# Kernel tuning notes

Hardware: AMD Instinct MI355X
Metric: run time of the kernel (lower is better)

The kernel has to match this reference:

```python
"""Hybrid gated parallel-mixer decoder block (causal), DEPTH layers plus final RMSNorm.

Inputs:
  x         (BATCH, SEQ, D_MODEL)  residual stream
  c         (BATCH, D_MODEL)       per-sequence conditioning vector
  norm_g    (DEPTH, D_MODEL)       pre-norm gains
  w_ada     (DEPTH, D_MODEL, 3*D_MODEL), b_ada (DEPTH, 3*D_MODEL)  adaLN shift/scale/gate
  w_in      (DEPTH, D_MODEL, IN_WIDTH)   single combined input projection
  pool_w    (DEPTH, POOL_GROUPS, PGW, PGW)  per-group linear maps of the pooling mixer
  pool_scale(DEPTH, POOL_WIDTH)      per-channel scale of the pooling mixer
  w_attn_br (DEPTH, ATTN_WIDTH, D_MODEL)  attention branch -> D_MODEL
  w_pool_br (DEPTH, POOL_WIDTH, D_MODEL)  pooling branch -> D_MODEL
  w_out     (DEPTH, D_MODEL, D_MODEL)     output projection of the merged branches
  rel_bias  (NUM_BUCKETS, N_ATTN_HEADS)   T5 relative-position bias, shared by all layers
  final_g   (D_MODEL,)                    final RMSNorm gain
Output: (BATCH, SEQ, D_MODEL)
"""
import math
import jax, jax.numpy as jnp
from jax import lax

D_MODEL = 1024
BATCH = 8
SEQ = 4096
DEPTH = 1

HEAD_DIM = 64
HEADS_PER_GROUP = 8
ATTN_GROUPS = ((128, 1), (512, 4), (2048, 16))
N_GROUPS = len(ATTN_GROUPS)
N_ATTN_HEADS = N_GROUPS * HEADS_PER_GROUP
ATTN_WIDTH = HEADS_PER_GROUP * HEAD_DIM
QKV_WIDTH = N_GROUPS * 3 * ATTN_WIDTH
BLOCK = 128
POOL_WINDOWS = (2, 4, 8, 16)
POOL_GROUPS = len(POOL_WINDOWS)
POOL_WIDTH = D_MODEL // 2
PGW = POOL_WIDTH // POOL_GROUPS
NUM_BUCKETS = 32
MAX_DISTANCE = 2048
EPS = 1e-6
SPLIT_POINTS = (QKV_WIDTH,
                QKV_WIDTH + ATTN_WIDTH,
                QKV_WIDTH + ATTN_WIDTH + POOL_WIDTH,
                QKV_WIDTH + ATTN_WIDTH + 2 * POOL_WIDTH,
                QKV_WIDTH + ATTN_WIDTH + 2 * POOL_WIDTH + D_MODEL)
IN_WIDTH = QKV_WIDTH + ATTN_WIDTH + 2 * POOL_WIDTH + 2 * D_MODEL


def rmsnorm(x, g):
    xf = x.astype(jnp.float32)
    y = xf * lax.rsqrt(jnp.mean(xf * xf, axis=-1, keepdims=True) + EPS)
    return (y * g.astype(jnp.float32)).astype(x.dtype)


def t5_bucket(n):
    """Causal T5 bucket of a non-negative token distance n (int32)."""
    max_exact = NUM_BUCKETS // 2
    nf = jnp.maximum(n, 1).astype(jnp.float32)
    large = max_exact + (jnp.log(nf / max_exact) / math.log(MAX_DISTANCE / max_exact)
                         * (NUM_BUCKETS - max_exact)).astype(jnp.int32)
    large = jnp.minimum(large, NUM_BUCKETS - 1)
    return jnp.where(n < max_exact, n, large)


def to_sub(t, dil):
    """[B, S, ...] -> [B*dil, S//dil, ...]; subsequence r holds positions l*dil + r."""
    B, S = t.shape[:2]
    L = S // dil
    t = t.reshape((B, L, dil) + t.shape[2:])
    t = jnp.moveaxis(t, 2, 1)
    return t.reshape((B * dil, L) + t.shape[3:])


def from_sub(t, B, dil):
    """[B*dil, L, ...] -> [B, L*dil, ...] (inverse of to_sub)."""
    L = t.shape[1]
    t = t.reshape((B, dil, L) + t.shape[2:])
    t = jnp.moveaxis(t, 1, 2)
    return t.reshape((B, L * dil) + t.shape[3:])


def dilated_window_attention(q, k, v, dil, n_back, bias_g):
    """Causal dilated sliding-window attention for one head group.
    q,k,v: [B, S, H, Dh]; query t attends keys t - j*dil, j = 0..n_back.
    Returns output [B, S, H, Dh] (f32) and log softmax-denominator [B, S, H] (f32)."""
    B, S, H, Dh = q.shape
    L = S // dil
    nb = -(-L // BLOCK)
    pad = nb * BLOCK - L
    Bd = B * dil

    def sub(t):
        return jnp.pad(to_sub(t, dil), ((0, 0), (0, pad), (0, 0), (0, 0)))

    def band(t):
        tp = jnp.pad(t, ((0, 0), (BLOCK, 0), (0, 0), (0, 0)))
        prev = tp[:, :-BLOCK].reshape(Bd, nb, BLOCK, H, Dh)
        cur = t.reshape(Bd, nb, BLOCK, H, Dh)
        return jnp.concatenate([prev, cur], axis=2)

    qb = sub(q).reshape(Bd, nb, BLOCK, H, Dh)
    kb = band(sub(k))
    vb = band(sub(v))

    i = jnp.arange(BLOCK)[:, None]
    j = jnp.arange(2 * BLOCK)[None, :]
    dist = BLOCK + i - j
    band_ok = (dist >= 0) & (dist <= n_back)
    key_ok = (jnp.arange(nb)[:, None, None] * BLOCK - BLOCK + j[None]) >= 0
    mask = band_ok[None] & key_ok
    bucket = t5_bucket(jnp.clip(dist, 0, n_back) * dil)
    bias = jnp.transpose(bias_g[bucket].astype(jnp.float32), (2, 0, 1))

    logits = jnp.einsum('znqhd,znkhd->znhqk', qb, kb).astype(jnp.float32) * (HEAD_DIM ** -0.5)
    logits = jnp.where(mask[None, :, None], logits + bias[None, None], -jnp.inf)
    m = jnp.max(logits, axis=-1, keepdims=True)
    p = jnp.exp(logits - m)
    denom = jnp.sum(p, axis=-1)
    o = jnp.einsum('znhqk,znkhd->znqhd', p.astype(vb.dtype), vb).astype(jnp.float32)
    o = o / jnp.moveaxis(denom, 2, 3)[..., None]
    lse = jnp.moveaxis(m[..., 0] + jnp.log(denom), 2, 3)

    o = o.reshape(Bd, nb * BLOCK, H, Dh)[:, :L]
    lse = lse.reshape(Bd, nb * BLOCK, H)[:, :L]
    return from_sub(o, B, dil), from_sub(lse, B, dil)


def multiscale_pool(u):
    """Causal PoolFormer token mixer: per channel group, trailing mean over window w minus token.
    u: [B, S, POOL_WIDTH] -> f32 [B, S, POOL_WIDTH]."""
    B, S, C = u.shape
    uf = u.astype(jnp.float32)
    csp = jnp.pad(jnp.cumsum(uf, axis=1), ((0, 0), (1, 0), (0, 0)))
    t = jnp.arange(S)
    outs = []
    for g, win in enumerate(POOL_WINDOWS):
        cg = csp[:, :, g * PGW:(g + 1) * PGW]
        lo = jnp.maximum(t + 1 - win, 0)
        s = cg[:, 1:] - cg[:, lo]
        cnt = jnp.minimum(t + 1, win).astype(jnp.float32)
        outs.append(s / cnt[None, :, None])
    return jnp.concatenate(outs, axis=-1) - uf


def setup_inputs(seed: int = 0) -> dict:
    key = jax.random.key(seed)
    ks = jax.random.split(key, 14)
    f32 = jnp.float32
    nrm = lambda k, shape, s: (jax.random.normal(k, shape, f32) * s).astype(f32)
    return {
        "x": nrm(ks[0], (BATCH, SEQ, D_MODEL), 1.0),
        "c": nrm(ks[1], (BATCH, D_MODEL), 1.0),
        "norm_g": 1.0 + nrm(ks[2], (DEPTH, D_MODEL), 0.05),
        "w_ada": nrm(ks[3], (DEPTH, D_MODEL, 3 * D_MODEL), 0.5 * D_MODEL ** -0.5),
        "b_ada": nrm(ks[4], (DEPTH, 3 * D_MODEL), 0.01),
        "w_in": nrm(ks[5], (DEPTH, D_MODEL, IN_WIDTH), D_MODEL ** -0.5),
        "pool_w": nrm(ks[6], (DEPTH, POOL_GROUPS, PGW, PGW), PGW ** -0.5),
        "pool_scale": 1.0 + nrm(ks[7], (DEPTH, POOL_WIDTH), 0.1),
        "w_attn_br": nrm(ks[8], (DEPTH, ATTN_WIDTH, D_MODEL), ATTN_WIDTH ** -0.5),
        "w_pool_br": nrm(ks[9], (DEPTH, POOL_WIDTH, D_MODEL), POOL_WIDTH ** -0.5),
        "w_out": nrm(ks[10], (DEPTH, D_MODEL, D_MODEL), D_MODEL ** -0.5),
        "rel_bias": nrm(ks[11], (NUM_BUCKETS, N_ATTN_HEADS), 0.5),
        "final_g": 1.0 + nrm(ks[12], (D_MODEL,), 0.05),
    }


def reference(x, c, norm_g, w_ada, b_ada, w_in, pool_w, pool_scale, w_attn_br, w_pool_br, w_out, rel_bias, final_g):
    B, S, D = x.shape
    for l in range(DEPTH):
        mod = c @ w_ada[l] + b_ada[l]
        shift, scale, gate = jnp.split(mod, 3, axis=-1)
        h = rmsnorm(x, norm_g[l]) * (1.0 + scale[:, None]) + shift[:, None]

        proj = h @ w_in[l]
        qkv, z_attn, u_pool, z_pool, g_attn, g_pool = jnp.split(proj, SPLIT_POINTS, axis=-1)
        qkv = qkv.reshape(B, S, N_GROUPS, 3, HEADS_PER_GROUP, HEAD_DIM)

        outs, lses = [], []
        for gi, (win, dil) in enumerate(ATTN_GROUPS):
            bias_g = rel_bias[:, gi * HEADS_PER_GROUP:(gi + 1) * HEADS_PER_GROUP]
            o, lse = dilated_window_attention(qkv[:, :, gi, 0], qkv[:, :, gi, 1], qkv[:, :, gi, 2],
                                              dil, win // dil, bias_g)
            outs.append(o)
            lses.append(lse)
        wts = jax.nn.softmax(jnp.stack(lses, axis=0), axis=0)
        attn = jnp.sum(wts[..., None] * jnp.stack(outs, axis=0), axis=0)
        attn = attn.reshape(B, S, ATTN_WIDTH).astype(x.dtype)
        y_attn = (attn * jax.nn.silu(z_attn)) @ w_attn_br[l]

        pooled = multiscale_pool(u_pool).reshape(B, S, POOL_GROUPS, PGW)
        mixed = jnp.einsum('bsgc,gce->bsge', pooled, pool_w[l].astype(jnp.float32))
        mixed = (mixed.reshape(B, S, POOL_WIDTH) * pool_scale[l]).astype(x.dtype)
        y_pool = (mixed * jax.nn.silu(z_pool)) @ w_pool_br[l]

        merged = jax.nn.sigmoid(g_attn) * y_attn + jax.nn.sigmoid(g_pool) * y_pool
        x = x + gate[:, None] * (merged @ w_out[l])
    return rmsnorm(x, final_g)
```

## Files before the change

### kernel.hip

```cpp
#include <hip/hip_runtime.h>
#include <cstdio>
#include <cstdint>

#ifndef PROBE_DUP
#define PROBE_DUP 0
#endif
#ifndef PROBE_SUB
#define PROBE_SUB 1
#endif
#ifndef MK_N_LAUNCHES
#define MK_N_LAUNCHES 1
#endif

constexpr int BATCH = 8, SEQ = 4096, DM = 1024, NTOK = BATCH * SEQ;
constexpr int INW = 8192, NMAIN = 6656, NVT = 1536;
constexpr float EPS = 1e-6f;
constexpr float LOG2E = 1.4426950408889634f;
constexpr float QSCALE = 0.125f * LOG2E;
constexpr float NEG_BIG = -1e30f;

namespace pg8 {
#define PG8_LAS __attribute__((address_space(3)))
typedef unsigned short bf16_t;
typedef short bf16x8 __attribute__((ext_vector_type(8)));
typedef float f32x4 __attribute__((ext_vector_type(4)));
typedef unsigned u32x4 __attribute__((ext_vector_type(4)));
constexpr int BM = 256, BK = 64, HALF = 128, HTB = HALF * BK * 2, STAGE_BYTES = 8 * HTB, NXCD = 8, WGM = 8;

__host__ __device__ __forceinline__ int lds_byte(int r, int c) { const int st = (r >> 4) * 2 + (c >> 5), rr = r & 15, cc = c & 31, ob = rr * 64 + cc * 2; return st * 1024 + (ob ^ (((ob >> 9) & 1) << 5)); }
__host__ __device__ __forceinline__ void stage_rc(int b, int& R, int& C) { const int st = b / 1024, sb = b % 1024, swz = sb ^ (((sb >> 9) & 1) << 5); R = (st >> 1) * 16 + swz / 64; C = (st & 1) * 32 + (swz % 64) / 2; }
__host__ __device__ __forceinline__ int perm32(int rho) { const int n = rho >> 4, i = rho & 15; return 8 * (i >> 2) + 4 * n + (i & 3); }
__host__ __device__ __forceinline__ int tau16(int k) { return ((k & 4) << 1) | ((k & 8) >> 1) | (k & 3); }
template <int BMODE> __host__ __device__ __forceinline__ int bmap(int Rb) {
    if (BMODE == 1) return 16 * (Rb >> 4) + tau16(Rb & 15);
    if (BMODE == 4) { const int blkh = Rb >> 4, lbl = blkh >> 2, r = blkh & 3; return (16 * lbl + tau16(Rb & 15)) * 4 + r; }
    if (BMODE == 16) return tau16(Rb & 15) * 16 + (Rb >> 4);
    return Rb;
}

struct Unit { int pm, pn; };
struct Gemm { const bf16_t* A; const bf16_t* Bt; int M, N, K; };

struct StaticOrder {
    int nM, nN, nwg, G, c;
    __host__ __device__ void init(int M, int N, int G_, int c_) { nM = M / BM; nN = N / BM; nwg = nM * nN; G = G_; c = c_; }
    __host__ __device__ bool next(int i, Unit& u) const {
        const long L = (long)i * G + c; if (L >= nwg) return false;
        int wgid = (int)L; { const int q = nwg / NXCD, r = nwg % NXCD, xcd = wgid % NXCD, off = wgid / NXCD; wgid = (xcd < r ? xcd * (q + 1) : r * (q + 1) + (xcd - r) * q) + off; }
        const int nig = WGM * nN, gid = wgid / nig, fm = gid * WGM, gsz = (nM - fm) < WGM ? (nM - fm) : WGM;
        u.pm = fm + ((wgid % nig) % gsz); u.pn = (wgid % nig) / gsz; return true;
    }
    __device__ __forceinline__ void a_ready(const Unit&) const {}
    __device__ __forceinline__ void done(const Unit&) const {}
};

__device__ __forceinline__ unsigned cvt_pk_bf16(float lo, float hi) { unsigned r; asm volatile("s_nop 1\n\tv_cvt_pk_bf16_f32 %0, %1, %2" : "=v"(r) : "v"(lo), "v"(hi)); return r; }
__device__ __forceinline__ float bf_lo(unsigned w) { return __uint_as_float(w << 16); }
__device__ __forceinline__ float bf_hi(unsigned w) { return __uint_as_float(w & 0xffff0000u); }
__device__ __forceinline__ float sigm(float v) { return __builtin_amdgcn_rcpf(1.f + __builtin_amdgcn_exp2f(-LOG2E * v)); }


constexpr size_t ABUF = (size_t)NTOK * 512;
struct EpiProj {
    static constexpr bool PERM = true, AFTER_DRAIN = false;
    bf16_t* act; bf16_t* sg;
    __device__ __forceinline__ void operator()(const f32x4 (&acc)[2][2][4][2], const Unit& u, int wr, int wc, int fr, int fq) const {
        const int pn = u.pn;
        if (pn < 12) {
            const int g = pn >> 2, type = (pn >> 1) & 1, sh = 2 * g, NB = 128 >> sh; char* base = (char*)(act + (size_t)(g * 3 + type) * ABUF);
            const float sc = type == 0 ? QSCALE : 1.f;
            const int b = u.pm >> 4, tt0 = (u.pm & 15) * 256 + wr * 64 + fr;
            const int dkhi = ((wc & 1) * 2 + (fq >> 1)) * 1024 + (fq & 1) * 512;
#pragma unroll
            for (int ai = 0; ai < 2; ++ai)
#pragma unroll
                for (int m = 0; m < 4; ++m) { const int tt = tt0 + ai * HALF + m * 16, r = tt & ((1 << sh) - 1), l = tt >> sh;
                    const int blk0 = (b * 8) * 128 + r * NB + (l >> 5); const int inb = dkhi + (l & 31) * 16;
#pragma unroll
                    for (int bj = 0; bj < 2; ++bj) { const int h = (pn & 1) * 4 + bj * 2 + (wc >> 1);
                        const f32x4 v0 = acc[ai][bj][m][0] * sc, v1 = acc[ai][bj][m][1] * sc;
                        u32x4 w; w.x = cvt_pk_bf16(v0[0], v0[1]); w.y = cvt_pk_bf16(v0[2], v0[3]); w.z = cvt_pk_bf16(v1[0], v1[1]); w.w = cvt_pk_bf16(v1[2], v1[3]);
                        *(u32x4*)(base + ((size_t)(blk0 + h * 128) << 12) + inb) = w; } }
            return;
        }
        if (pn < 18) {
            const int j = (pn - 12) >> 1; bf16_t* base = act + (size_t)9 * ABUF + (j == 1 ? 2 * ABUF : (j == 2 ? ABUF : 0));
            const int row0 = u.pm * BM + wr * 64 + fr;
#pragma unroll
            for (int ai = 0; ai < 2; ++ai)
#pragma unroll
                for (int m = 0; m < 4; ++m) { const int tok = row0 + ai * HALF + m * 16;
#pragma unroll
                    for (int bj = 0; bj < 2; ++bj) { const int c8 = (pn & 1) * 32 + bj * 16 + wc * 4 + fq; f32x4 v0 = acc[ai][bj][m][0], v1 = acc[ai][bj][m][1];
                        if (j != 1) {
#pragma unroll
                            for (int e = 0; e < 4; ++e) { v0[e] = v0[e] * sigm(v0[e]); v1[e] = v1[e] * sigm(v1[e]); } }
                        u32x4 w; w.x = cvt_pk_bf16(v0[0], v0[1]); w.y = cvt_pk_bf16(v0[2], v0[3]); w.z = cvt_pk_bf16(v1[0], v1[1]); w.w = cvt_pk_bf16(v1[2], v1[3]);
                        *(u32x4*)(base + ((size_t)c8 * NTOK + tok) * 8) = w; } }
            return;
        }
        bf16_t* base; int ldc, colt, mode;
        { const int j = (pn - 18) >> 2; base = sg + (size_t)j * ((size_t)NTOK * 1024); ldc = 1024; colt = ((pn - 18) & 3) * 256; mode = 3; }
        const int row0 = u.pm * BM + wr * 64 + fr, col0 = colt + wc * 32 + 8 * fq;
#pragma unroll
        for (int ai = 0; ai < 2; ++ai)
#pragma unroll
            for (int m = 0; m < 4; ++m) { bf16_t* rowp = base + (size_t)(row0 + ai * HALF + m * 16) * ldc + col0;
#pragma unroll
                for (int bj = 0; bj < 2; ++bj) { f32x4 v0 = acc[ai][bj][m][0], v1 = acc[ai][bj][m][1];
                    if (mode == 2) {
#pragma unroll
                        for (int e = 0; e < 4; ++e) { v0[e] = v0[e] * sigm(v0[e]); v1[e] = v1[e] * sigm(v1[e]); } }
                    else if (mode == 3) {
#pragma unroll
                        for (int e = 0; e < 4; ++e) { v0[e] = sigm(v0[e]); v1[e] = sigm(v1[e]); } }
                    u32x4 w; w.x = cvt_pk_bf16(v0[0], v0[1]); w.y = cvt_pk_bf16(v0[2], v0[3]); w.z = cvt_pk_bf16(v1[0], v1[1]); w.w = cvt_pk_bf16(v1[2], v1[3]);
                    *(u32x4*)(rowp + bj * HALF) = w; } }
    }
};
template <int DIL> struct EpiVT {
    static constexpr bool PERM = true, AFTER_DRAIN = false;
    bf16_t* VT;
    __device__ __forceinline__ void operator()(const f32x4 (&acc)[2][2][4][2], const Unit& u, int wr, int wc, int fr, int fq) const {
        const int pn = u.pn, b = pn >> 4;
#pragma unroll
        for (int bj = 0; bj < 2; ++bj) {
            const int blk = bj * 8 + wc * 2 + (fq >> 1), h16 = fq & 1; int vb;
            if (DIL == 1) vb = 16 * (pn & 15) + blk;
            else if (DIL == 4) { const int lbl = blk >> 2, r = blk & 3; vb = r * 64 + 4 * (pn & 15) + lbl; }
            else vb = blk * 16 + (pn & 15);
#pragma unroll
            for (int ai = 0; ai < 2; ++ai) { const int h = u.pm * 4 + ai * 2 + wr;
                bf16_t* bp = VT + ((size_t)((b * 8 + h) * 256 + vb) << 10) + h16 * 8;
#pragma unroll
                for (int m = 0; m < 4; ++m) { const int d = m * 16 + fr;
                    const f32x4 v0 = acc[ai][bj][m][0], v1 = acc[ai][bj][m][1];
                    u32x4 w; w.x = cvt_pk_bf16(v0[0], v0[1]); w.y = cvt_pk_bf16(v0[2], v0[3]); w.z = cvt_pk_bf16(v1[0], v1[1]); w.w = cvt_pk_bf16(v1[2], v1[3]);
                    *(u32x4*)(bp + d * 16) = w; } }
        }
    }
};
struct EpiMix {
    static constexpr bool PERM = true, AFTER_DRAIN = false;
    bf16_t* ZP; const float* pscale; bf16_t* DST;
    __device__ __forceinline__ void operator()(const f32x4 (&acc)[2][2][4][2], const Unit& u, int wr, int wc, int fr, int fq) const {
        const int row0 = u.pm * BM + wr * 64 + fr, col0 = u.pn * BM + wc * 32 + 8 * fq;
        f32x4 sv[2][2];
#pragma unroll
        for (int bj = 0; bj < 2; ++bj)
#pragma unroll
            for (int n = 0; n < 2; ++n) sv[bj][n] = *(const f32x4*)(pscale + col0 + bj * HALF + 4 * n);
#pragma unroll
        for (int ai = 0; ai < 2; ++ai)
#pragma unroll
            for (int m = 0; m < 4; ++m) { bf16_t* rowp = ZP + (size_t)(row0 + ai * HALF + m * 16) * 512 + col0;
#pragma unroll
                for (int bj = 0; bj < 2; ++bj) { const u32x4 z = *(const u32x4*)(rowp + bj * HALF);
                    const f32x4 v0 = acc[ai][bj][m][0] * sv[bj][0], v1 = acc[ai][bj][m][1] * sv[bj][1];
                    u32x4 w; w.x = cvt_pk_bf16(v0[0] * bf_lo(z.x), v0[1] * bf_hi(z.x)); w.y = cvt_pk_bf16(v0[2] * bf_lo(z.y), v0[3] * bf_hi(z.y));
                    w.z = cvt_pk_bf16(v1[0] * bf_lo(z.z), v1[1] * bf_hi(z.z)); w.w = cvt_pk_bf16(v1[2] * bf_lo(z.w), v1[3] * bf_hi(z.w));
                    *(u32x4*)(DST + (rowp - ZP) + bj * HALF) = w; } }
    }
};
template <bool FIRST> struct EpiGate {
    static constexpr bool PERM = true, AFTER_DRAIN = false;
    const bf16_t* gate; const bf16_t* prev; bf16_t* out;
    __device__ __forceinline__ void operator()(const f32x4 (&acc)[2][2][4][2], const Unit& u, int wr, int wc, int fr, int fq) const {
        const int row0 = u.pm * BM + wr * 64 + fr, col0 = u.pn * BM + wc * 32 + 8 * fq;
#pragma unroll
        for (int ai = 0; ai < 2; ++ai)
#pragma unroll
            for (int m = 0; m < 4; ++m) { const size_t off = (size_t)(row0 + ai * HALF + m * 16) * 1024 + col0;
#pragma unroll
                for (int bj = 0; bj < 2; ++bj) { const u32x4 gt = *(const u32x4*)(gate + off + bj * HALF);
                    const f32x4 a0 = acc[ai][bj][m][0], a1 = acc[ai][bj][m][1];
                    float r[8] = {a0[0] * bf_lo(gt.x), a0[1] * bf_hi(gt.x), a0[2] * bf_lo(gt.y), a0[3] * bf_hi(gt.y), a1[0] * bf_lo(gt.z), a1[1] * bf_hi(gt.z), a1[2] * bf_lo(gt.w), a1[3] * bf_hi(gt.w)};
                    if (!FIRST) { const u32x4 p = *(const u32x4*)(prev + off + bj * HALF);
                        r[0] += bf_lo(p.x); r[1] += bf_hi(p.x); r[2] += bf_lo(p.y); r[3] += bf_hi(p.y); r[4] += bf_lo(p.z); r[5] += bf_hi(p.z); r[6] += bf_lo(p.w); r[7] += bf_hi(p.w); }
                    u32x4 w; w.x = cvt_pk_bf16(r[0], r[1]); w.y = cvt_pk_bf16(r[2], r[3]); w.z = cvt_pk_bf16(r[4], r[5]); w.w = cvt_pk_bf16(r[6], r[7]);
                    *(u32x4*)(out + off + bj * HALF) = w; } }
    }
};
struct EpiFinal {
    static constexpr bool PERM = false, AFTER_DRAIN = false;
    const float* x; float* out; const float* gate; float* rowsq;
    __device__ __forceinline__ void operator()(const f32x4 (&acc)[2][2][4][2], const Unit& u, int wr, int wc, int fr, int fq) const {
        const int row0 = u.pm * BM + wr * 64 + fr, col0 = u.pn * BM + wc * 32 + 4 * fq;
        const float* gp = gate + (size_t)((u.pm * BM) / SEQ) * 1024 + col0;
        f32x4 gv[2][2];
#pragma unroll
        for (int bj = 0; bj < 2; ++bj)
#pragma unroll
            for (int n = 0; n < 2; ++n) gv[bj][n] = *(const f32x4*)(gp + bj * HALF + n * 16);
#pragma unroll
        for (int ai = 0; ai < 2; ++ai)
#pragma unroll
            for (int m = 0; m < 4; ++m) { const int row = row0 + ai * HALF + m * 16; const size_t off = (size_t)row * 1024 + col0; float sq = 0.f;
#pragma unroll
                for (int bj = 0; bj < 2; ++bj)
#pragma unroll
                    for (int n = 0; n < 2; ++n) { const f32x4 xv = *(const f32x4*)(x + off + bj * HALF + n * 16); const f32x4 o = xv + gv[bj][n] * acc[ai][bj][m][n];
                        sq += (o[0] * o[0] + o[1] * o[1]) + (o[2] * o[2] + o[3] * o[3]); *(f32x4*)(out + off + bj * HALF + n * 16) = o; }
                sq += __shfl_xor(sq, 16); sq += __shfl_xor(sq, 32);
                if (fq == 0) rowsq[(size_t)row * 16 + u.pn * 4 + wc] = sq; }
    }
};

template <class Epi, class Sched, bool ALIGN_EPI = false, bool SP2 = false, int BMODE = 0, int AMODE = 0>
__device__ __forceinline__ void gemm_phase(PG8_LAS unsigned char* lds, const Gemm g, const Sched& S, const Epi& E) {
    const int tid = threadIdx.x, wid = __builtin_amdgcn_readfirstlane(tid >> 6), lane = tid & 63, wr = wid >> 2, wc = wid & 3, fr = lane & 15, fq = lane >> 4;
    const int K = g.K, nt = K / BK;
    unsigned voffA[2], voffB[2];
#pragma unroll
    for (int i = 0; i < 2; ++i) { int R, C; stage_rc(tid * 16 + i * 8192, R, C); const int Rb = Epi::PERM ? ((R & ~31) + perm32(R & 31)) : R;
        voffA[i] = AMODE == 1 ? (unsigned)((C >> 3) * NTOK + R) * 16u : (unsigned)(R * K + C) * 2u; voffB[i] = (unsigned)(bmap<BMODE>(Rb) * K + C) * 2u; }
    const size_t kstep = (size_t)(BK * 2);
    const size_t kstepA = AMODE == 1 ? (size_t)8 * NTOK * 16 : kstep;
    const size_t hstepB_nat = (size_t)HALF * K * 2;
    const size_t hstep = AMODE == 1 ? (size_t)HALF * 16 : hstepB_nat;
    const size_t hstepB = (BMODE == 16) ? (size_t)8 * K * 2 : hstepB_nat;
    const size_t tstep = 2 * hstep, tstepB = 2 * hstepB_nat;
    const unsigned ldsw = (unsigned)wid * 1024u;
    const int aoff = lds_byte(wr * 64 + fr, fq * 8), boff = lds_byte(wc * 32 + fr, fq * 8);
#define PG8_SA(b, h) (((b) * 2 + (h)) * HTB)
#define PG8_SB(b, h) ((4 + (b) * 2 + (h)) * HTB)
#define PG8_STAGE(bufoff, gbase, voff) do { _Pragma("unroll") for (int _i = 0; _i < 2; ++_i) \
        __builtin_amdgcn_global_load_lds((const unsigned*)((const char*)(gbase) + (voff)[_i]), (PG8_LAS unsigned*)(lds + (bufoff) + ldsw + _i * 8192), 16, 0, 0); } while (0)
#define PG8_LDA(dst, b, h) do { _Pragma("unroll") for (int m = 0; m < 4; ++m) _Pragma("unroll") for (int k = 0; k < 2; ++k) dst[m][k] = *(const PG8_LAS bf16x8*)(lds + PG8_SA(b, h) + aoff + m * 2048 + k * 1024); } while (0)
#define PG8_LDB(dst, b, h) do { _Pragma("unroll") for (int n = 0; n < 2; ++n) _Pragma("unroll") for (int k = 0; k < 2; ++k) dst[n][k] = *(const PG8_LAS bf16x8*)(lds + PG8_SB(b, h) + boff + n * 2048 + k * 1024); } while (0)
#define PG8_MMA(ai, bj, At, Bt) do { __builtin_amdgcn_s_setprio(1); _Pragma("unroll") for (int m = 0; m < 4; ++m) _Pragma("unroll") for (int n = 0; n < 2; ++n) _Pragma("unroll") for (int k = 0; k < 2; ++k) \
        acc[ai][bj][m][n] = __builtin_amdgcn_mfma_f32_16x16x32_bf16(Bt[n][k], At[m][k], acc[ai][bj][m][n], 0, 0, 0); __builtin_amdgcn_s_setprio(0); } while (0)
#define PG8_WAIT_V(n) asm volatile("s_waitcnt vmcnt(" #n ")" ::: "memory")
#define PG8_WAIT_L(n) asm volatile("s_waitcnt lgkmcnt(" #n ")" ::: "memory")
#define PG8_BAR __builtin_amdgcn_s_barrier()
#define PG8_SCHED __builtin_amdgcn_sched_barrier(0)
    Unit cur, nxt; int ui = 0;
    if (!S.next(0, cur)) return;
    f32x4 acc[2][2][4][2];
#pragma unroll
    for (int a = 0; a < 2; ++a)
#pragma unroll
        for (int b = 0; b < 2; ++b)
#pragma unroll
            for (int m = 0; m < 4; ++m)
#pragma unroll
                for (int n = 0; n < 2; ++n) acc[a][b][m][n] = (f32x4){0.f, 0.f, 0.f, 0.f};
    bf16x8 At[4][2], B0[2][2], B1[2][2];
    const char* cA = (const char*)g.A + (size_t)cur.pm * tstep; const char* cB = (const char*)g.Bt + (size_t)cur.pn * tstepB;
    S.a_ready(cur);
    if constexpr (SP2) {
        PG8_STAGE(PG8_SB(0, 0), cB, voffB); PG8_STAGE(PG8_SB(0, 1), cB + hstepB, voffB); PG8_STAGE(PG8_SA(0, 0), cA, voffA); PG8_STAGE(PG8_SA(0, 1), cA + hstep, voffA);
        if (wr == 1) PG8_BAR;
        PG8_WAIT_V(2); PG8_BAR;
        PG8_STAGE(PG8_SB(1, 0), cB + kstep, voffB); PG8_STAGE(PG8_SA(1, 0), cA + kstepA, voffA); PG8_STAGE(PG8_SB(1, 1), cB + hstepB + kstep, voffB);
        PG8_WAIT_V(6); PG8_BAR;
    } else {
        PG8_STAGE(PG8_SB(0, 0), cB, voffB); PG8_STAGE(PG8_SA(0, 0), cA, voffA); PG8_STAGE(PG8_SB(0, 1), cB + hstepB, voffB); PG8_STAGE(PG8_SA(0, 1), cA + hstep, voffA);
        if (wr == 1) PG8_BAR;
        PG8_WAIT_V(4); PG8_BAR;
        PG8_STAGE(PG8_SB(1, 0), cB + kstep, voffB); PG8_STAGE(PG8_SA(1, 0), cA + kstepA, voffA); PG8_STAGE(PG8_SB(1, 1), cB + hstepB + kstep, voffB);
        PG8_WAIT_V(6); PG8_BAR;
    }
    for (;;) {
        const bool has_next = S.next(ui + 1, nxt);
        const char* nA = has_next ? (const char*)g.A + (size_t)nxt.pm * tstep : cA; const char* nB = has_next ? (const char*)g.Bt + (size_t)nxt.pn * tstepB : cB;
        for (int t = 0; t < nt; t += 2) {
            const bool last = (t == nt - 2);
            const char* a1 = cA + (size_t)(t + 1) * kstepA;
            const char* a2 = last ? nA : cA + (size_t)(t + 2) * kstepA; const char* b2 = last ? nB : cB + (size_t)(t + 2) * kstep;
            const char* a3 = a2 + kstepA; const char* b3 = b2 + kstep;
            if (last && has_next) S.a_ready(nxt);
            if constexpr (SP2) {
            PG8_LDB(B0, 0, 0); PG8_LDB(B1, 0, 1); PG8_SCHED; PG8_LDA(At, 0, 0); PG8_STAGE(PG8_SA(1, 1), a1 + hstep, voffA);
            PG8_WAIT_V(8); PG8_WAIT_L(0); PG8_BAR; PG8_MMA(0, 0, At, B0); PG8_MMA(0, 1, At, B1); PG8_BAR; PG8_SCHED;
            PG8_LDA(At, 0, 1); PG8_STAGE(PG8_SB(0, 0), b2, voffB); PG8_STAGE(PG8_SB(0, 1), b2 + hstepB, voffB); PG8_STAGE(PG8_SA(0, 0), a2, voffA);
            PG8_WAIT_V(8); PG8_WAIT_L(0); PG8_BAR; PG8_MMA(1, 0, At, B0); PG8_MMA(1, 1, At, B1); PG8_BAR; PG8_SCHED;
            PG8_LDB(B0, 1, 0); PG8_LDB(B1, 1, 1); PG8_SCHED; PG8_LDA(At, 1, 0); PG8_STAGE(PG8_SA(0, 1), a2 + hstep, voffA);
            PG8_WAIT_V(8); PG8_WAIT_L(0); PG8_BAR; PG8_MMA(0, 0, At, B0); PG8_MMA(0, 1, At, B1); PG8_BAR; PG8_SCHED;
            PG8_LDA(At, 1, 1); PG8_STAGE(PG8_SB(1, 0), b3, voffB); PG8_STAGE(PG8_SB(1, 1), b3 + hstepB, voffB); PG8_STAGE(PG8_SA(1, 0), a3, voffA);
            PG8_WAIT_V(8); PG8_WAIT_L(0); PG8_BAR; PG8_MMA(1, 0, At, B0); PG8_MMA(1, 1, At, B1); PG8_BAR; PG8_SCHED;
            } else {
            PG8_LDB(B0, 0, 0); PG8_SCHED; PG8_LDA(At, 0, 0); PG8_STAGE(PG8_SA(1, 1), a1 + hstep, voffA);
            PG8_WAIT_L(8); PG8_BAR; PG8_WAIT_L(0); PG8_MMA(0, 0, At, B0); PG8_BAR; PG8_SCHED;
            PG8_LDB(B1, 0, 1); PG8_STAGE(PG8_SB(0, 0), b2, voffB);
            PG8_BAR; PG8_WAIT_L(0); PG8_MMA(0, 1, At, B1); PG8_BAR;
            PG8_LDA(At, 0, 1); PG8_STAGE(PG8_SA(0, 0), a2, voffA);
            PG8_BAR; PG8_WAIT_L(0); PG8_MMA(1, 0, At, B0); PG8_BAR; PG8_SCHED;
            PG8_STAGE(PG8_SB(0, 1), b2 + hstepB, voffB);
            PG8_WAIT_V(6); PG8_BAR; PG8_MMA(1, 1, At, B1); PG8_BAR;
            PG8_LDB(B0, 1, 0); PG8_SCHED; PG8_LDA(At, 1, 0); PG8_STAGE(PG8_SA(0, 1), a2 + hstep, voffA);
            PG8_WAIT_L(8); PG8_BAR; PG8_WAIT_L(0); PG8_MMA(0, 0, At, B0); PG8_BAR; PG8_SCHED;
            PG8_LDB(B1, 1, 1); PG8_STAGE(PG8_SB(1, 0), b3, voffB);
            PG8_BAR; PG8_WAIT_L(0); PG8_MMA(0, 1, At, B1); PG8_BAR;
            PG8_LDA(At, 1, 1); PG8_STAGE(PG8_SA(1, 0), a3, voffA);
            PG8_BAR; PG8_WAIT_L(0); PG8_MMA(1, 0, At, B0); PG8_BAR; PG8_SCHED;
            PG8_STAGE(PG8_SB(1, 1), b3 + hstepB, voffB);
            PG8_WAIT_V(6); PG8_BAR; PG8_MMA(1, 1, At, B1); PG8_BAR;
            }
        }
        if constexpr (ALIGN_EPI) { if (wr == 0) PG8_BAR; }
        if constexpr (!Epi::AFTER_DRAIN) { E(acc, cur, wr, wc, fr, fq); S.done(cur); }
        if (!has_next) break;
#pragma unroll
        for (int a = 0; a < 2; ++a)
#pragma unroll
            for (int b = 0; b < 2; ++b)
#pragma unroll
                for (int m = 0; m < 4; ++m)
#pragma unroll
                    for (int n = 0; n < 2; ++n) acc[a][b][m][n] = (f32x4){0.f, 0.f, 0.f, 0.f};
        cur = nxt; cA = nA; cB = nB; ++ui;
        if constexpr (ALIGN_EPI) { if (wr == 1) PG8_BAR; }
    }
    PG8_WAIT_V(0);
    if constexpr (!ALIGN_EPI) { if (wr == 0) PG8_BAR; }
    PG8_BAR;
#undef PG8_SA
#undef PG8_SB
#undef PG8_STAGE
#undef PG8_LDA
#undef PG8_LDB
#undef PG8_MMA
#undef PG8_WAIT_V
#undef PG8_WAIT_L
// ... 71 lines not shown
        sum = 0u; cnt = 0u; mine = 0u;
#pragma unroll
        for (unsigned j = 0; j < 16; ++j) { const unsigned c = xb_ld(&bar[XB_XCNT(j)]); sum += c; cnt += (c > 0u) ? 1u : 0u; mine = (j == x) ? c : mine; }
        if (sum == G) break;
        __builtin_amdgcn_s_sleep(1);
        if ((++sp & 255u) == 0u) { if (xb_ld(&bar[XB_TMO])) break; if (sp > XB_SPIN_CAP) { atomicAdd(&bar[XB_TMO], 1u); break; } }
    }
    nloc = mine > 0u ? mine : 1u; nx = cnt > 0u ? cnt : 1u;
}
__device__ __forceinline__ void xcd_barrier(const XcdBarrier& b) {
    asm volatile("s_waitcnt vmcnt(0)" ::: "memory");
    __syncthreads();
    if (threadIdx.x == 0) {
        unsigned* bar = b.bar;
        __builtin_amdgcn_s_waitcnt(0);
        unsigned nloc = b.st[0], nx = b.st[1];
        if (nloc == 0u) { xcd_barrier_complete(bar, b.x, nloc, nx); b.st[0] = nloc; b.st[1] = nx; }
        const unsigned old = xb_add(&bar[XB_XSUB(b.x)], 1u);
        const unsigned gen = old / nloc;
        if (old + 1u == (gen + 1u) * nloc) {
            __builtin_amdgcn_fence(__ATOMIC_RELEASE, "agent");
            asm volatile("s_waitcnt vmcnt(0)" ::: "memory");
            const unsigned og = xb_add(&bar[XB_TOP], 1u);
            const unsigned tg = og / nx;
            if (og + 1u == (tg + 1u) * nx) xb_add(&bar[XB_TOPGEN], 1u);
            else XB_SPIN(xb_ld(&bar[XB_TOPGEN]) == tg, bar);
            __builtin_amdgcn_fence(__ATOMIC_ACQUIRE, "agent");
            xb_add(&bar[XB_XGEN(b.x)], 1u);
            asm volatile("s_waitcnt vmcnt(0)" ::: "memory");
        } else {
            XB_SPIN(xb_ld(&bar[XB_XGEN(b.x)]) == gen, bar);
            __builtin_amdgcn_fence(__ATOMIC_ACQUIRE, "agent");
            asm volatile("s_waitcnt vmcnt(0)" ::: "memory");
        }
    }
    __syncthreads();
}

struct Frame {
    LAS unsigned char* lds;
    volatile LAS unsigned* MISC;
    gu32* ctl;
    int tid, lane, wave;
    int vcu, G;
    unsigned char* ws;
};

__device__ __forceinline__ float wave_sum(float v) {
#pragma unroll
    for (int o = 1; o < 64; o <<= 1) v += __shfl_xor(v, o);
    return v;
}

__device__ __forceinline__ void transpose_item(const float* W, int K, int N, int k0, int n0, bf16* dstrow0, LAS float* scr, int lane) {
#pragma unroll 8
    for (int i = 0; i < 32; ++i) { const int kk = 2 * i + (lane >> 5); scr[kk * 33 + (lane & 31)] = W[(size_t)(k0 + kk) * N + n0 + (lane & 31)]; }
    LDS_WAIT(); asm volatile("" ::: "memory");
    const int c = lane & 7;
#pragma unroll
    for (int j = 0; j < 4; ++j) { const int n = (lane >> 3) + 8 * j; const LAS float* s = scr + (8 * c) * 33 + n;
        v4u o; o.x = pk2(s[0 * 33], s[1 * 33]); o.y = pk2(s[2 * 33], s[3 * 33]); o.z = pk2(s[4 * 33], s[5 * 33]); o.w = pk2(s[6 * 33], s[7 * 33]);
        *(GAS v4u*)(dstrow0 + (size_t)n * K + k0 + 8 * c) = o; }
    LDS_WAIT(); asm volatile("" ::: "memory");
}
__device__ __forceinline__ int win_dest_row(int n) {
    if (n < 4608) { const int g = n / 1536, rem = n % 1536, type = rem / 512, j = rem % 512;
        return type == 2 ? NMAIN + g * 512 + j : g * 1024 + type * 512 + j; }
    return 3072 + (n - 4608);
}
__device__ __forceinline__ int t5_bucket(int n) {
    if (n < 16) return n;
    int large = 16 + (int)(logf((float)n / 16.0f) / logf(128.0f) * 16.0f);
    return large < 31 ? large : 31;
}
__device__ __forceinline__ void p0_prologue(Frame& F, const float* const* in) {
    LAS float* scr = (LAS float*)(F.lds + RING_OFF + F.wave * 16384);
    const int gw = F.vcu * NWAVES + F.wave, NGW = F.G * NWAVES;
    const float* w_in = in[5]; const float* pool_w = in[6]; const float* w_att = in[8]; const float* w_pool = in[9]; const float* w_out = in[10];
    bf16* WMAIN = (bf16*)(F.ws + WS_WMAIN);
    constexpr int I_IN = (1024 / 64) * (INW / 32), I_BR = (512 / 64) * (1024 / 32), I_OUT = (1024 / 64) * (1024 / 32);
    constexpr int NITEMS = I_IN + 2 * I_BR + I_OUT;
    for (int it = gw; it < NITEMS; it += NGW) {
        int r = it;
        if (r < I_IN) { const int nblk = INW / 32, kb = r / nblk, nb = r % nblk; transpose_item(w_in, 1024, INW, 64 * kb, 32 * nb, WMAIN + (size_t)win_dest_row(32 * nb) * 1024, scr, F.lane); continue; } r -= I_IN;
        if (r < I_BR) { const int nblk = 1024 / 32, kb = r / nblk, nb = r % nblk; transpose_item(w_att, 512, 1024, 64 * kb, 32 * nb, (bf16*)(F.ws + WS_WATT) + (size_t)(32 * nb) * 512, scr, F.lane); continue; } r -= I_BR;
        if (r < I_BR) { const int nblk = 1024 / 32, kb = r / nblk, nb = r % nblk; transpose_item(w_pool, 512, 1024, 64 * kb, 32 * nb, (bf16*)(F.ws + WS_WPOOL) + (size_t)(32 * nb) * 512, scr, F.lane); continue; } r -= I_BR;
        { const int nblk = 1024 / 32, kb = r / nblk, nb = r % nblk; transpose_item(w_out, 1024, 1024, 64 * kb, 32 * nb, (bf16*)(F.ws + WS_WOUT) + (size_t)(32 * nb) * 1024, scr, F.lane); }
    }
    { const float* c = in[1]; const float* w_ada = in[3]; float* MODP = (float*)(F.ws + WS_MODP);
      for (int task = gw; task < 48 * 32; task += NGW) { const int cg = task % 48, kc = task / 48, col = cg * 64 + F.lane;
          float a[8];
#pragma unroll
          for (int b = 0; b < 8; ++b) a[b] = 0.f;
#pragma unroll 8
          for (int k = 0; k < 32; ++k) { const int kk = kc * 32 + k; const float w = w_ada[(size_t)kk * 3072 + col];
#pragma unroll
              for (int b = 0; b < 8; ++b) a[b] += c[b * 1024 + kk] * w; }
#pragma unroll
          for (int b = 0; b < 8; ++b) MODP[((size_t)kc * 8 + b) * 3072 + col] = a[b]; } }
    const int gt = gw * 64 + F.lane, NT = NGW * 64;
    { bf16* PW = (bf16*)(F.ws + WS_PWBD);
      for (int ch = gt; ch < 4 * 4 * 8 * 64; ch += NT) { const int ln = ch & 63, ks = (ch >> 6) & 7, et = (ch >> 9) & 3, g = ch >> 11, e = et * 32 + (ln & 31), c0 = 16 * ks + 8 * (ln >> 5);
          const float* p = pool_w + (size_t)g * 16384 + (size_t)c0 * 128 + e;
          v4u o; o.x = pk2(p[0], p[128]); o.y = pk2(p[256], p[384]); o.z = pk2(p[512], p[640]); o.w = pk2(p[768], p[896]);
          *(GAS v4u*)(PW + (size_t)ch * 8) = o; } }
    { const float* rel_bias = in[11]; float* BD = (float*)(F.ws + WS_BT);
      for (int e = gt; e < 24 * 129; e += NT) { const int gh = e / 129, dist = e % 129, g = gh >> 3; const int dil = g == 0 ? 1 : (g == 1 ? 4 : 16);
          BD[e] = rel_bias[t5_bucket(dist * dil) * 24 + gh] * LOG2E; } }
}

__device__ __forceinline__ void p1_hrows(Frame& F, const float* const* in) {
    const float* x = in[0]; const float* norm_g = in[2]; const float* b_ada = in[4];
    const float* MODP = (const float*)(F.ws + WS_MODP);
    LAS float* av = (LAS float*)(F.lds + RING_OFF); LAS float* sv = av + 1024;
    const int wg = blockIdx.x, b = wg >> 5;
    for (int k = F.tid; k < 1024; k += NWAVES * 64) { float sh = b_ada[k], sc = b_ada[1024 + k], gt = b_ada[2048 + k];
        for (int kc = 0; kc < 32; ++kc) { const float* p = MODP + ((size_t)kc * 8 + b) * 3072; sh += p[k]; sc += p[1024 + k]; gt += p[2048 + k]; }
        av[k] = norm_g[k] * (1.f + sc); sv[k] = sh;
        if ((wg & 31) == 0) ((float*)(F.ws + WS_MOD))[b * 1024 + k] = gt; }
    LDS_WAIT(); __syncthreads();
    bf16* H = (bf16*)(F.ws + WS_H);
    for (int i = 0; i < 16; i += 4) { const int row0 = wg * 128 + F.wave * 16 + i;
        f32x4 v[4][4]; float s[4];
#pragma unroll
        for (int rr = 0; rr < 4; ++rr) { const GAS f32x4* xr = (const GAS f32x4*)(x + (size_t)(row0 + rr) * 1024) + F.lane;
#pragma unroll
            for (int j = 0; j < 4; ++j) v[rr][j] = xr[64 * j]; }
#pragma unroll
        for (int rr = 0; rr < 4; ++rr) { float t = 0.f;
#pragma unroll
            for (int j = 0; j < 4; ++j) t += (v[rr][j].x * v[rr][j].x + v[rr][j].y * v[rr][j].y) + (v[rr][j].z * v[rr][j].z + v[rr][j].w * v[rr][j].w);
            s[rr] = t; }
#pragma unroll
        for (int o = 1; o < 64; o <<= 1) {
#pragma unroll
            for (int rr = 0; rr < 4; ++rr) s[rr] += __shfl_xor(s[rr], o); }
#pragma unroll
        for (int rr = 0; rr < 4; ++rr) { const float rstd = 1.f / sqrtf(s[rr] * (1.f / 1024.f) + EPS);
            GAS v2u* o8 = (GAS v2u*)(H + (size_t)(row0 + rr) * 1024) + F.lane;
#pragma unroll
// ... 171 lines not shown
#pragma unroll
            for (int rr = 0; rr < 4; ++rr) s[rr] += __shfl_xor(s[rr], o); }
#pragma unroll
        for (int rr = 0; rr < 4; ++rr) { const float rstd = 1.f / sqrtf(__shfl(s[rr], 0) * (1.f / 1024.f) + EPS);
            GAS f32x4* dr = (GAS f32x4*)(dst + (size_t)(row0 + rr) * 1024) + F.lane;
#pragma unroll
            for (int j = 0; j < 4; ++j) dr[64 * j] = v[rr][j] * rstd * gv[j]; } }
}

struct Args { const float* in[13]; float* out; unsigned char* ws; int ph_lo, ph_hi, li, pad; };
__global__ void __launch_bounds__(NWAVES * 64, 2) mixer_fwd(Args args) {
    extern __shared__ __attribute__((aligned(16))) unsigned char lds[];
    Frame F;
    F.lds = (LAS unsigned char*)lds;
    F.MISC = (volatile LAS unsigned*)(F.lds + MISC_OFF);
    F.tid = threadIdx.x; F.lane = F.tid & 63; F.wave = __builtin_amdgcn_readfirstlane(F.tid >> 6);
    F.G = gridDim.x; { const int bx = blockIdx.x; F.vcu = (F.G % 8 == 0) ? (bx % 8) * (F.G / 8) + bx / 8 : bx; }
    F.ws = args.ws; F.ctl = (gu32*)(args.ws + WS_CTL);
    for (int u = F.tid; u < (LDS_BYTES - LDSCTL_OFF) / 4; u += NWAVES * 64) ((LAS unsigned*)(F.lds + LDSCTL_OFF))[u] = 0u;
    __syncthreads();
    XcdBarrier bar; bar.bar = (unsigned*)(F.ctl + CW_BAR); bar.x = 0; bar.st = nullptr;
    if (N_LAUNCHES == 1) bar = xcd_barrier_post((unsigned*)(F.ctl + CW_BAR), F.MISC + 8);
#define GRID_BAR() do { if (N_LAUNCHES == 1) xcd_barrier(bar); } while (0)
    const int lo = args.ph_lo, hi = args.ph_hi;
#define IN(k) (lo <= (k) && (k) < hi)
#define BOTH(k) (IN(k) && IN((k) + 1))
    bf16* ACT = (bf16*)(F.ws + WS_ACT);
    const int G = F.G, bid = (int)blockIdx.x;

    const bool dm = args.pad != 0;
    if (IN(0)) { p0_prologue(F, args.in); if (BOTH(0)) GRID_BAR(); }
    if (IN(1)) { p1_hrows(F, args.in); if (BOTH(1)) GRID_BAR(); }
    if (IN(2)) {
        { pg8::Gemm g{(const bf16*)(F.ws + WS_H), (const bf16*)(F.ws + WS_WMAIN), NTOK, NMAIN, 1024}; pg8::StaticOrder S; S.init(NTOK, NMAIN, G, bid);
          pg8::EpiProj E{ACT, (bf16*)args.out};
          pg8::gemm_phase<pg8::EpiProj, pg8::StaticOrder, true, true, 0>(F.lds + RING_OFF, g, S, E); }
        { pg8::Gemm g{(const bf16*)(F.ws + WS_WV), (const bf16*)(F.ws + WS_H), 512, NTOK, 1024}; pg8::StaticOrder S; S.init(512, NTOK, G, bid);
          pg8::EpiVT<1> E{ACT + 2 * pg8::ABUF};
          pg8::gemm_phase<pg8::EpiVT<1>, pg8::StaticOrder, false, true, 1>(F.lds + RING_OFF, g, S, E); }
        { pg8::Gemm g{(const bf16*)(F.ws + WS_WV) + (size_t)512 * 1024, (const bf16*)(F.ws + WS_H), 512, NTOK, 1024}; pg8::StaticOrder S; S.init(512, NTOK, G, bid);
          pg8::EpiVT<4> E{ACT + 5 * pg8::ABUF};
          pg8::gemm_phase<pg8::EpiVT<4>, pg8::StaticOrder, false, true, 4>(F.lds + RING_OFF, g, S, E); }
        { pg8::Gemm g{(const bf16*)(F.ws + WS_WV) + (size_t)1024 * 1024, (const bf16*)(F.ws + WS_H), 512, NTOK, 1024}; pg8::StaticOrder S; S.init(512, NTOK, G, bid);
          pg8::EpiVT<16> E{ACT + 8 * pg8::ABUF};
          pg8::gemm_phase<pg8::EpiVT<16>, pg8::StaticOrder, false, true, 16>(F.lds + RING_OFF, g, S, E); }
        if (BOTH(2)) GRID_BAR();
    }
    if (IN(3)) { if (!(dm && PROBE_SUB == 2)) p3_attention(F, dm); if (!(dm && PROBE_SUB == 1)) p3_poolmix(F, args.in[7], dm); if (BOTH(3)) GRID_BAR(); }
    if (IN(4)) {
        p4_combine(F, dm);
        if (BOTH(4)) GRID_BAR();
    }
    if (IN(5)) {
        { pg8::Gemm g{ACT + 9 * pg8::ABUF, (const bf16*)(F.ws + WS_WATT), NTOK, 1024, 512}; pg8::StaticOrder S; S.init(NTOK, 1024, G, bid);
          pg8::EpiGate<true> E{(const bf16*)args.out, nullptr, (bf16*)(F.ws + WS_PART)};
          pg8::gemm_phase<pg8::EpiGate<true>, pg8::StaticOrder, true, true, 0, 1>(F.lds + RING_OFF, g, S, E); }
        { pg8::Gemm g{ACT + 10 * pg8::ABUF, (const bf16*)(F.ws + WS_WPOOL), NTOK, 1024, 512}; pg8::StaticOrder S; S.init(NTOK, 1024, G, bid);
          pg8::EpiGate<false> E{(const bf16*)args.out + (size_t)NTOK * 1024, (const bf16*)(F.ws + WS_PART), (bf16*)(F.ws + WS_MG)};
          pg8::gemm_phase<pg8::EpiGate<false>, pg8::StaticOrder, true, true, 0, 1>(F.lds + RING_OFF, g, S, E); }
        if (BOTH(5)) GRID_BAR();
    }
    if (IN(6)) {
        { pg8::Gemm g{(const bf16*)(F.ws + WS_MG), (const bf16*)(F.ws + WS_WOUT), NTOK, 1024, 1024}; pg8::StaticOrder S; S.init(NTOK, 1024, G, bid);
          pg8::EpiFinal E{args.in[0], args.out, (const float*)(F.ws + WS_MOD), (float*)(F.ws + WS_ROWSQ)};
          pg8::gemm_phase<pg8::EpiFinal, pg8::StaticOrder, true, true, 0>(F.lds + RING_OFF, g, S, E); }
        if (BOTH(6)) GRID_BAR();
    }
    if (IN(7)) { p7_final_norm(F, args.in[12], args.out, dm ? (float*)(F.ws + WS_ACT) : args.out); }
#undef IN
#undef BOTH
}

extern "C" void kernel_launch(void* const* d_in, const int* in_sizes, int n_in, void* d_out, int out_size, void* d_ws, size_t ws_size, hipStream_t stream) {
    static int grid = 0;
    if (grid == 0) {
        if (n_in != 13 || in_sizes[0] != NTOK * DM || out_size != NTOK * DM || ws_size < WS_END) { fprintf(stderr, "kernel_launch: unexpected shapes (n_in %d, in0 %d, out %d, ws %zu); nothing launched\n", n_in, n_in > 0 ? in_sizes[0] : -1, out_size, ws_size); grid = -1; return; }
        int dev = 0, cus = 0, per_cu = 0;
        if (hipGetDevice(&dev) != hipSuccess || hipDeviceGetAttribute(&cus, hipDeviceAttributeMultiprocessorCount, dev) != hipSuccess) { grid = -1; return; }
        if (hipFuncSetAttribute((const void*)mixer_fwd, hipFuncAttributeMaxDynamicSharedMemorySize, LDS_BYTES) != hipSuccess) { fprintf(stderr, "kernel_launch: hipFuncSetAttribute failed\n"); grid = -1; return; }
        if (hipOccupancyMaxActiveBlocksPerMultiprocessor(&per_cu, (const void*)mixer_fwd, NWAVES * 64, LDS_BYTES) != hipSuccess || per_cu < 1) { fprintf(stderr, "kernel_launch: occupancy query says %d blocks per CU\n", per_cu); (void)hipGetLastError(); grid = -1; return; }
        grid = cus;
        if (grid != 256) { fprintf(stderr, "kernel_launch: built for 256 CUs, device has %d\n", cus); grid = -1; return; }
    }
    if (grid < 0) return;
    if (hipMemsetAsync((char*)d_ws + WS_CTL, 0, CTL_ZERO_BYTES, stream) != hipSuccess) return;
    Args a{};
    for (int i = 0; i < 13; ++i) a.in[i] = (const float*)d_in[i];
    a.out = (float*)d_out; a.ws = (unsigned char*)d_ws;
    if (N_LAUNCHES == 1) {
        a.ph_lo = 0; a.ph_hi = NPHASE; a.li = 0;
        void* kargs[] = {&a};
        hipError_t e = hipLaunchCooperativeKernel((const void*)mixer_fwd, dim3(grid), dim3(NWAVES * 64), kargs, LDS_BYTES, stream);
        if (e != hipSuccess) fprintf(stderr, "kernel_launch: cooperative launch failed: %s\n", hipGetErrorString(e));
    } else {
        for (int li = 0; li < NPHASE; ++li) { a.ph_lo = li; a.ph_hi = li + 1; a.li = li;
            for (int rep = (PROBE_DUP >> li) & 1; rep >= 0; --rep) { a.pad = rep;
                hipLaunchKernelGGL(mixer_fwd, dim3(grid), dim3(NWAVES * 64), LDS_BYTES, stream, a); } }
    }
}
```

Baseline: 1.090 ms.

## Fuse attention and pooling branch GEMMs into one K=1024 GEMM with mid-K gate rescale

The two branch projections (attn@w_attn_br and pool@w_pool_br, each K=512) become a single GEMM over K=1024. The two transposed weights are packed side by side, and the two activation buffers are assumed to be adjacent. At the K midpoint, a new mid() hook scales the accumulator by sigmoid(g_attn)/sigmoid(g_pool), and the epilogue multiplies by sigmoid(g_pool). This removes one GEMM phase, along with the partial-sum write and read and the second epilogue pass. In exchange it adds per-element gate loads and reciprocals in the middle of the main loop, and the divide-then-multiply trick changes rounding.

```diff
diff --git a/kernel.hip b/kernel.hip
--- a/kernel.hip
+++ b/kernel.hip
@@ -62,7 +62,7 @@
 
 constexpr size_t ABUF = (size_t)NTOK * 512;
 struct EpiProj {
-    static constexpr bool PERM = true, AFTER_DRAIN = false;
+    static constexpr bool PERM = true, AFTER_DRAIN = false; static constexpr int MIDK = 0;
     bf16_t* act; bf16_t* sg;
     __device__ __forceinline__ void operator()(const f32x4 (&acc)[2][2][4][2], const Unit& u, int wr, int wc, int fr, int fq) const {
         const int pn = u.pn;
@@ -119,7 +119,7 @@
     }
 };
 template <int DIL> struct EpiVT {
-    static constexpr bool PERM = true, AFTER_DRAIN = false;
+    static constexpr bool PERM = true, AFTER_DRAIN = false; static constexpr int MIDK = 0;
     bf16_t* VT;
     __device__ __forceinline__ void operator()(const f32x4 (&acc)[2][2][4][2], const Unit& u, int wr, int wc, int fr, int fq) const {
         const int pn = u.pn, b = pn >> 4;
@@ -141,7 +141,7 @@
     }
 };
 struct EpiMix {
-    static constexpr bool PERM = true, AFTER_DRAIN = false;
+    static constexpr bool PERM = true, AFTER_DRAIN = false; static constexpr int MIDK = 0;
     bf16_t* ZP; const float* pscale; bf16_t* DST;
     __device__ __forceinline__ void operator()(const f32x4 (&acc)[2][2][4][2], const Unit& u, int wr, int wc, int fr, int fq) const {
         const int row0 = u.pm * BM + wr * 64 + fr, col0 = u.pn * BM + wc * 32 + 8 * fq;
@@ -162,9 +162,26 @@
                     *(u32x4*)(DST + (rowp - ZP) + bj * HALF) = w; } }
     }
 };
-template <bool FIRST> struct EpiGate {
-    static constexpr bool PERM = true, AFTER_DRAIN = false;
-    const bf16_t* gate; const bf16_t* prev; bf16_t* out;
+struct EpiMerge {
+    static constexpr bool PERM = true, AFTER_DRAIN = false; static constexpr int MIDK = 8;
+    const bf16_t* sga; const bf16_t* sgp; bf16_t* out;
+    static __device__ __forceinline__ float clampg(float v) { return fmaxf(v, 1e-30f); }
+    __device__ __forceinline__ void mid(f32x4 (&acc)[2][2][4][2], const Unit& u, int wr, int wc, int fr, int fq) const {
+        int row0 = u.pm * BM + wr * 64 + fr, col0 = u.pn * BM + wc * 32 + 8 * fq;
+        asm volatile("" : "+v"(row0), "+v"(col0));
+#pragma unroll
+        for (int ai = 0; ai < 2; ++ai)
+#pragma unroll
+            for (int m = 0; m < 4; ++m) { const size_t off = (size_t)(row0 + ai * HALF + m * 16) * 1024 + col0;
+#pragma unroll
+                for (int bj = 0; bj < 2; ++bj) { const u32x4 ga = *(const u32x4*)(sga + off + bj * HALF), gp = *(const u32x4*)(sgp + off + bj * HALF);
+                    f32x4& a0 = acc[ai][bj][m][0]; f32x4& a1 = acc[ai][bj][m][1];
+                    a0[0] *= bf_lo(ga.x) * __builtin_amdgcn_rcpf(clampg(bf_lo(gp.x))); a0[1] *= bf_hi(ga.x) * __builtin_amdgcn_rcpf(clampg(bf_hi(gp.x)));
+                    a0[2] *= bf_lo(ga.y) * __builtin_amdgcn_rcpf(clampg(bf_lo(gp.y))); a0[3] *= bf_hi(ga.y) * __builtin_amdgcn_rcpf(clampg(bf_hi(gp.y)));
+                    a1[0] *= bf_lo(ga.z) * __builtin_amdgcn_rcpf(clampg(bf_lo(gp.z))); a1[1] *= bf_hi(ga.z) * __builtin_amdgcn_rcpf(clampg(bf_hi(gp.z)));
+                    a1[2] *= bf_lo(ga.w) * __builtin_amdgcn_rcpf(clampg(bf_lo(gp.w))); a1[3] *= bf_hi(ga.w) * __builtin_amdgcn_rcpf(clampg(bf_hi(gp.w))); }
+                asm volatile("" ::: "memory"); }
+    }
     __device__ __forceinline__ void operator()(const f32x4 (&acc)[2][2][4][2], const Unit& u, int wr, int wc, int fr, int fq) const {
         const int row0 = u.pm * BM + wr * 64 + fr, col0 = u.pn * BM + wc * 32 + 8 * fq;
 #pragma unroll
@@ -172,17 +189,15 @@
 #pragma unroll
             for (int m = 0; m < 4; ++m) { const size_t off = (size_t)(row0 + ai * HALF + m * 16) * 1024 + col0;
 #pragma unroll
-                for (int bj = 0; bj < 2; ++bj) { const u32x4 gt = *(const u32x4*)(gate + off + bj * HALF);
+                for (int bj = 0; bj < 2; ++bj) { const u32x4 gp = *(const u32x4*)(sgp + off + bj * HALF);
                     const f32x4 a0 = acc[ai][bj][m][0], a1 = acc[ai][bj][m][1];
-                    float r[8] = {a0[0] * bf_lo(gt.x), a0[1] * bf_hi(gt.x), a0[2] * bf_lo(gt.y), a0[3] * bf_hi(gt.y), a1[0] * bf_lo(gt.z), a1[1] * bf_hi(gt.z), a1[2] * bf_lo(gt.w), a1[3] * bf_hi(gt.w)};
-                    if (!FIRST) { const u32x4 p = *(const u32x4*)(prev + off + bj * HALF);
-                        r[0] += bf_lo(p.x); r[1] += bf_hi(p.x); r[2] += bf_lo(p.y); r[3] += bf_hi(p.y); r[4] += bf_lo(p.z); r[5] += bf_hi(p.z); r[6] += bf_lo(p.w); r[7] += bf_hi(p.w); }
-                    u32x4 w; w.x = cvt_pk_bf16(r[0], r[1]); w.y = cvt_pk_bf16(r[2], r[3]); w.z = cvt_pk_bf16(r[4], r[5]); w.w = cvt_pk_bf16(r[6], r[7]);
+                    u32x4 w; w.x = cvt_pk_bf16(a0[0] * clampg(bf_lo(gp.x)), a0[1] * clampg(bf_hi(gp.x))); w.y = cvt_pk_bf16(a0[2] * clampg(bf_lo(gp.y)), a0[3] * clampg(bf_hi(gp.y)));
+                    w.z = cvt_pk_bf16(a1[0] * clampg(bf_lo(gp.z)), a1[1] * clampg(bf_hi(gp.z))); w.w = cvt_pk_bf16(a1[2] * clampg(bf_lo(gp.w)), a1[3] * clampg(bf_hi(gp.w)));
                     *(u32x4*)(out + off + bj * HALF) = w; } }
     }
 };
 struct EpiFinal {
-    static constexpr bool PERM = false, AFTER_DRAIN = false;
+    static constexpr bool PERM = false, AFTER_DRAIN = false; static constexpr int MIDK = 0;
     const float* x; float* out; const float* gate; float* rowsq;
     __device__ __forceinline__ void operator()(const f32x4 (&acc)[2][2][4][2], const Unit& u, int wr, int wc, int fr, int fq) const {
         const int row0 = u.pm * BM + wr * 64 + fr, col0 = u.pn * BM + wc * 32 + 4 * fq;
@@ -270,6 +285,7 @@
             const char* a2 = last ? nA : cA + (size_t)(t + 2) * kstepA; const char* b2 = last ? nB : cB + (size_t)(t + 2) * kstep;
             const char* a3 = a2 + kstepA; const char* b3 = b2 + kstep;
             if (last && has_next) S.a_ready(nxt);
+            if constexpr (Epi::MIDK > 0) { if (t == Epi::MIDK) E.mid(acc, cur, wr, wc, fr, fq); }
             if constexpr (SP2) {
             PG8_LDB(B0, 0, 0); PG8_LDB(B1, 0, 1); PG8_SCHED; PG8_LDA(At, 0, 0); PG8_STAGE(PG8_SA(1, 1), a1 + hstep, voffA);
             PG8_WAIT_V(8); PG8_WAIT_L(0); PG8_BAR; PG8_MMA(0, 0, At, B0); PG8_MMA(0, 1, At, B1); PG8_BAR; PG8_SCHED;
@@ -447,7 +463,7 @@
     return v;
 }
 
-__device__ __forceinline__ void transpose_item(const float* W, int K, int N, int k0, int n0, bf16* dstrow0, LAS float* scr, int lane) {
+__device__ __forceinline__ void transpose_item(const float* W, int K, int N, int k0, int n0, bf16* dstrow0, LAS float* scr, int lane, int ldd) {
 #pragma unroll 8
     for (int i = 0; i < 32; ++i) { const int kk = 2 * i + (lane >> 5); scr[kk * 33 + (lane & 31)] = W[(size_t)(k0 + kk) * N + n0 + (lane & 31)]; }
     LDS_WAIT(); asm volatile("" ::: "memory");
@@ -455,7 +471,7 @@
 #pragma unroll
     for (int j = 0; j < 4; ++j) { const int n = (lane >> 3) + 8 * j; const LAS float* s = scr + (8 * c) * 33 + n;
         v4u o; o.x = pk2(s[0 * 33], s[1 * 33]); o.y = pk2(s[2 * 33], s[3 * 33]); o.z = pk2(s[4 * 33], s[5 * 33]); o.w = pk2(s[6 * 33], s[7 * 33]);
-        *(GAS v4u*)(dstrow0 + (size_t)n * K + k0 + 8 * c) = o; }
+        *(GAS v4u*)(dstrow0 + (size_t)n * ldd + k0 + 8 * c) = o; }
     LDS_WAIT(); asm volatile("" ::: "memory");
 }
 __device__ __forceinline__ int win_dest_row(int n) {
@@ -477,10 +493,10 @@
     constexpr int NITEMS = I_IN + 2 * I_BR + I_OUT;
     for (int it = gw; it < NITEMS; it += NGW) {
         int r = it;
-        if (r < I_IN) { const int nblk = INW / 32, kb = r / nblk, nb = r % nblk; transpose_item(w_in, 1024, INW, 64 * kb, 32 * nb, WMAIN + (size_t)win_dest_row(32 * nb) * 1024, scr, F.lane); continue; } r -= I_IN;
-        if (r < I_BR) { const int nblk = 1024 / 32, kb = r / nblk, nb = r % nblk; transpose_item(w_att, 512, 1024, 64 * kb, 32 * nb, (bf16*)(F.ws + WS_WATT) + (size_t)(32 * nb) * 512, scr, F.lane); continue; } r -= I_BR;
-        if (r < I_BR) { const int nblk = 1024 / 32, kb = r / nblk, nb = r % nblk; transpose_item(w_pool, 512, 1024, 64 * kb, 32 * nb, (bf16*)(F.ws + WS_WPOOL) + (size_t)(32 * nb) * 512, scr, F.lane); continue; } r -= I_BR;
-        { const int nblk = 1024 / 32, kb = r / nblk, nb = r % nblk; transpose_item(w_out, 1024, 1024, 64 * kb, 32 * nb, (bf16*)(F.ws + WS_WOUT) + (size_t)(32 * nb) * 1024, scr, F.lane); }
+        if (r < I_IN) { const int nblk = INW / 32, kb = r / nblk, nb = r % nblk; transpose_item(w_in, 1024, INW, 64 * kb, 32 * nb, WMAIN + (size_t)win_dest_row(32 * nb) * 1024, scr, F.lane, 1024); continue; } r -= I_IN;
+        if (r < I_BR) { const int nblk = 1024 / 32, kb = r / nblk, nb = r % nblk; transpose_item(w_att, 512, 1024, 64 * kb, 32 * nb, (bf16*)(F.ws + WS_WATT) + (size_t)(32 * nb) * 1024, scr, F.lane, 1024); continue; } r -= I_BR;
+        if (r < I_BR) { const int nblk = 1024 / 32, kb = r / nblk, nb = r % nblk; transpose_item(w_pool, 512, 1024, 64 * kb, 32 * nb, (bf16*)(F.ws + WS_WATT) + (size_t)(32 * nb) * 1024 + 512, scr, F.lane, 1024); continue; } r -= I_BR;
+        { const int nblk = 1024 / 32, kb = r / nblk, nb = r % nblk; transpose_item(w_out, 1024, 1024, 64 * kb, 32 * nb, (bf16*)(F.ws + WS_WOUT) + (size_t)(32 * nb) * 1024, scr, F.lane, 1024); }
     }
     { const float* c = in[1]; const float* w_ada = in[3]; float* MODP = (float*)(F.ws + WS_MODP);
       for (int task = gw; task < 48 * 32; task += NGW) { const int cg = task % 48, kc = task / 48, col = cg * 64 + F.lane;
@@ -758,12 +774,9 @@
         if (BOTH(4)) GRID_BAR();
     }
     if (IN(5)) {
-        { pg8::Gemm g{ACT + 9 * pg8::ABUF, (const bf16*)(F.ws + WS_WATT), NTOK, 1024, 512}; pg8::StaticOrder S; S.init(NTOK, 1024, G, bid);
-          pg8::EpiGate<true> E{(const bf16*)args.out, nullptr, (bf16*)(F.ws + WS_PART)};
-          pg8::gemm_phase<pg8::EpiGate<true>, pg8::StaticOrder, true, true, 0, 1>(F.lds + RING_OFF, g, S, E); }
-        { pg8::Gemm g{ACT + 10 * pg8::ABUF, (const bf16*)(F.ws + WS_WPOOL), NTOK, 1024, 512}; pg8::StaticOrder S; S.init(NTOK, 1024, G, bid);
-          pg8::EpiGate<false> E{(const bf16*)args.out + (size_t)NTOK * 1024, (const bf16*)(F.ws + WS_PART), (bf16*)(F.ws + WS_MG)};
-          pg8::gemm_phase<pg8::EpiGate<false>, pg8::StaticOrder, true, true, 0, 1>(F.lds + RING_OFF, g, S, E); }
+        { pg8::Gemm g{ACT + 9 * pg8::ABUF, (const bf16*)(F.ws + WS_WATT), NTOK, 1024, 1024}; pg8::StaticOrder S; S.init(NTOK, 1024, G, bid);
+          pg8::EpiMerge E{(const bf16*)args.out, (const bf16*)args.out + (size_t)NTOK * 1024, (bf16*)(F.ws + WS_MG)};
+          pg8::gemm_phase<pg8::EpiMerge, pg8::StaticOrder, true, true, 0, 1>(F.lds + RING_OFF, g, S, E); }
         if (BOTH(5)) GRID_BAR();
     }
     if (IN(6)) {
```

After: 1.074 ms. About the same (-1.4%).
